# Performance work log

Hardware: AMD Instinct MI355X
Metric: run time of the kernel (lower is better)

The kernel has to match this reference:

```python
"""Hybrid streaming-encoder trunk: 4 interleaved layers over a shared residual stream.

Layer i uses token mixer (i mod 3):
  0: chunked attention over a 9-chunk key band with learned clipped relative-position bias
  1: Griffin RG-LRU recurrent branch (causal depthwise conv + real-gated linear recurrence)
  2: forgetting attention (FoX): softmax attention with cumulative log-forget-gate bias
Each branch is Mamba-style widened: its single combined input projection also emits a
SiLU gate path that multiplies the branch output before the output projection.
Sandwich RMSNorm: x <- x + RMSNorm_post(mixer(RMSNorm_pre(x))).

Input  x: (BATCH, SEQ, D_MODEL) float32
Output  : (BATCH, SEQ, D_MODEL)
"""
import jax, jax.numpy as jnp
from jax import lax

D_MODEL = 2048
BATCH = 16
SEQ = 2048
DEPTH = 4

CHUNK = 64
N_MIXERS = 3
N_A = (DEPTH + 2) // 3
N_B = (DEPTH + 1) // 3
N_C = DEPTH // 3

A_HEADS = 16
A_HEAD_DIM = D_MODEL // A_HEADS
A_WIDTH = A_HEADS * A_HEAD_DIM
LEFT_CHUNKS = 8
BAND = (LEFT_CHUNKS + 1) * CHUNK
REL_CLIP = 256
N_REL = 2 * REL_CLIP + 1

RG_WIDTH = 5 * D_MODEL // 4
RG_BLOCKS = 16
RG_BLOCK = RG_WIDTH // RG_BLOCKS
CONV_WIDTH = 4
RG_C = 8.0

C_HEADS = 16
C_HEAD_DIM = D_MODEL // C_HEADS
C_WIDTH = C_HEADS * C_HEAD_DIM
Q_BLOCK = 128

RMS_EPS = 1e-6
NEG_INF = -1e30


def rmsnorm(x, g):
    xf = x.astype(jnp.float32)
    y = xf * lax.rsqrt(jnp.mean(xf * xf, axis=-1, keepdims=True) + RMS_EPS)
    return (y * g.astype(jnp.float32)).astype(x.dtype)


def chunked_rel_attention(q, k, v, rel_bias):
    """q,k,v: (B,S,H,dh); rel_bias: (H, N_REL). Each chunk attends to its own chunk and
    the LEFT_CHUNKS previous chunks (gathered key band of BAND frames)."""
    B, S, H, dh = q.shape
    n_chunks = S // CHUNK
    pad = LEFT_CHUNKS * CHUNK
    kp = jnp.pad(k, ((0, 0), (pad, 0), (0, 0), (0, 0)))
    vp = jnp.pad(v, ((0, 0), (pad, 0), (0, 0), (0, 0)))
    dist = pad + jnp.arange(CHUNK)[:, None] - jnp.arange(BAND)[None, :]
    idx = jnp.clip(dist, -REL_CLIP, REL_CLIP) + REL_CLIP
    bias = rel_bias.astype(jnp.float32)[:, idx]
    scale = A_HEAD_DIM ** -0.5
    band_offsets = jnp.arange(BAND)

    def one_chunk(c):
        start = c * CHUNK
        qb = lax.dynamic_slice_in_dim(q, start, CHUNK, axis=1)
        kb = lax.dynamic_slice_in_dim(kp, start, BAND, axis=1)
        vb = lax.dynamic_slice_in_dim(vp, start, BAND, axis=1)
        s = jnp.einsum('bqhd,bkhd->bhqk', qb, kb).astype(jnp.float32) * scale + bias
        valid = (start - pad + band_offsets) >= 0
        s = jnp.where(valid[None, None, None, :], s, NEG_INF)
        p = jax.nn.softmax(s, axis=-1).astype(vb.dtype)
        return jnp.einsum('bhqk,bkhd->bqhd', p, vb)

    out = lax.map(one_chunk, jnp.arange(n_chunks))
    return out.transpose(1, 0, 2, 3, 4).reshape(B, S, H * dh)


def mixer_a(h, w_in, rel_bias, w_out):
    B, S, _ = h.shape
    proj = jnp.einsum('bsd,de->bse', h, w_in)
    q, k, v, g = jnp.split(proj, 4, axis=-1)
    shp = (B, S, A_HEADS, A_HEAD_DIM)
    o = chunked_rel_attention(q.reshape(shp), k.reshape(shp), v.reshape(shp), rel_bias)
    return jnp.einsum('bse,ed->bsd', o * jax.nn.silu(g), w_out)


def causal_depthwise_conv(x, w, b):
    """x: (B,S,D); w: (CONV_WIDTH, D) taps; left-padded causal depthwise convolution."""
    S = x.shape[1]
    xp = jnp.pad(x, ((0, 0), (CONV_WIDTH - 1, 0), (0, 0)))
    y = xp[:, 0:S] * w[0]
    for t in range(1, CONV_WIDTH):
        y = y + xp[:, t:t + S] * w[t]
    return y + b


def rg_lru(x, w_a, b_a, w_x, b_x, lam):
    """Real-gated linear recurrent unit. x: (B,S,RG_WIDTH)."""
    B, S, _ = x.shape
    xf = x.astype(jnp.float32)
    xb = xf.reshape(B, S, RG_BLOCKS, RG_BLOCK)
    r = jax.nn.sigmoid(jnp.einsum('bsnd,nde->bsne', xb, w_a.astype(jnp.float32)) + b_a.astype(jnp.float32))
    i = jax.nn.sigmoid(jnp.einsum('bsnd,nde->bsne', xb, w_x.astype(jnp.float32)) + b_x.astype(jnp.float32))
    r = r.reshape(B, S, RG_WIDTH)
    i = i.reshape(B, S, RG_WIDTH)
    log_a = -RG_C * jax.nn.softplus(-lam.astype(jnp.float32)) * r
    a = jnp.exp(log_a)
    u = jnp.sqrt(-jnp.expm1(2.0 * log_a)) * (i * xf)

    def combine(left, right):
        a1, b1 = left
        a2, b2 = right
        return a1 * a2, a2 * b1 + b2

    _, hs = lax.associative_scan(combine, (a, u), axis=1)
    return hs.astype(x.dtype)


def mixer_b(h, w_in, conv_w, conv_b, gate_a_w, gate_a_b, gate_x_w, gate_x_b, lam, w_out):
    proj = jnp.einsum('bsd,de->bse', h, w_in)
    xr, g = jnp.split(proj, 2, axis=-1)
    xr = causal_depthwise_conv(xr, conv_w, conv_b)
    hr = rg_lru(xr, gate_a_w, gate_a_b, gate_x_w, gate_x_b, lam)
    return jnp.einsum('bse,ed->bsd', hr * jax.nn.silu(g), w_out)


def forgetting_attention(q, k, v, log_f):
    """q,k,v: (B,S,H,dh); log_f: (B,S,H) float32 log forget gates.
    logit[t,s] = q_t.k_s/sqrt(dh) + sum_{s<j<=t} log f_j, s <= t."""
    B, S, H, dh = q.shape
    n_blocks = S // Q_BLOCK
    cum = jnp.cumsum(log_f, axis=1).transpose(0, 2, 1)
    kpos = jnp.arange(S)
    scale = C_HEAD_DIM ** -0.5

    def one_block(blk):
        start = blk * Q_BLOCK
        qb = lax.dynamic_slice_in_dim(q, start, Q_BLOCK, axis=1)
        cq = lax.dynamic_slice_in_dim(cum, start, Q_BLOCK, axis=2)
        s = jnp.einsum('bqhd,bkhd->bhqk', qb, k).astype(jnp.float32) * scale
        s = s + (cq[..., :, None] - cum[..., None, :])
        qpos = start + jnp.arange(Q_BLOCK)
        s = jnp.where((kpos[None, :] <= qpos[:, None])[None, None], s, NEG_INF)
        p = jax.nn.softmax(s, axis=-1).astype(v.dtype)
        return jnp.einsum('bhqk,bkhd->bqhd', p, v)

    out = lax.map(one_block, jnp.arange(n_blocks))
    return out.transpose(1, 0, 2, 3, 4).reshape(B, S, H * dh)


def mixer_c(h, w_in, f_bias, w_out):
    B, S, _ = h.shape
    proj = jnp.einsum('bsd,de->bse', h, w_in)
    q, k, v, g, f_logit = jnp.split(proj, [C_WIDTH, 2 * C_WIDTH, 3 * C_WIDTH, 4 * C_WIDTH], axis=-1)
    shp = (B, S, C_HEADS, C_HEAD_DIM)
    log_f = jax.nn.log_sigmoid(f_logit.astype(jnp.float32) + f_bias.astype(jnp.float32))
    o = forgetting_attention(q.reshape(shp), k.reshape(shp), v.reshape(shp), log_f)
    return jnp.einsum('bse,ed->bsd', o * jax.nn.silu(g), w_out)


def _dense(k, shape, fan_in):
    return jax.random.normal(k, shape, jnp.float32) * (fan_in ** -0.5)


def setup_inputs(seed: int = 0) -> dict:
    key = jax.random.key(seed)
    ks = jax.random.split(key, 20)
    x = jax.random.normal(ks[0], (BATCH, SEQ, D_MODEL), jnp.float32)
    norm_pre = 1.0 + 0.02 * jax.random.normal(ks[1], (DEPTH, D_MODEL), jnp.float32)
    norm_post = 1.0 + 0.02 * jax.random.normal(ks[2], (DEPTH, D_MODEL), jnp.float32)
    a_w_in = _dense(ks[3], (N_A, D_MODEL, 4 * A_WIDTH), D_MODEL)
    a_rel_bias = 0.1 * jax.random.normal(ks[4], (N_A, A_HEADS, N_REL), jnp.float32)
    a_w_out = _dense(ks[5], (N_A, A_WIDTH, D_MODEL), A_WIDTH)
    b_w_in = _dense(ks[6], (N_B, D_MODEL, 2 * RG_WIDTH), D_MODEL)
    b_conv_w = _dense(ks[7], (N_B, CONV_WIDTH, RG_WIDTH), CONV_WIDTH)
    b_conv_b = 0.01 * jax.random.normal(ks[8], (N_B, RG_WIDTH), jnp.float32)
    b_gate_a_w = _dense(ks[9], (N_B, RG_BLOCKS, RG_BLOCK, RG_BLOCK), RG_BLOCK)
    b_gate_a_b = 0.01 * jax.random.normal(ks[10], (N_B, RG_BLOCKS, RG_BLOCK), jnp.float32)
    b_gate_x_w = _dense(ks[11], (N_B, RG_BLOCKS, RG_BLOCK, RG_BLOCK), RG_BLOCK)
    b_gate_x_b = 0.01 * jax.random.normal(ks[12], (N_B, RG_BLOCKS, RG_BLOCK), jnp.float32)
    u = jax.random.uniform(ks[13], (N_B, RG_WIDTH), jnp.float32, minval=0.9, maxval=0.999)
    a0 = u ** (1.0 / RG_C)
    b_lambda = jnp.log(a0) - jnp.log1p(-a0)
    b_w_out = _dense(ks[14], (N_B, RG_WIDTH, D_MODEL), RG_WIDTH)
    c_w_in = _dense(ks[15], (N_C, D_MODEL, 4 * C_WIDTH + C_HEADS), D_MODEL)
    c_f_bias = 3.0 + 0.5 * jax.random.normal(ks[16], (N_C, C_HEADS), jnp.float32)
    c_w_out = _dense(ks[17], (N_C, C_WIDTH, D_MODEL), C_WIDTH)
    return {"x": x, "norm_pre": norm_pre, "norm_post": norm_post,
            "a_w_in": a_w_in, "a_rel_bias": a_rel_bias, "a_w_out": a_w_out,
            "b_w_in": b_w_in, "b_conv_w": b_conv_w, "b_conv_b": b_conv_b,
            "b_gate_a_w": b_gate_a_w, "b_gate_a_b": b_gate_a_b,
            "b_gate_x_w": b_gate_x_w, "b_gate_x_b": b_gate_x_b,
            "b_lambda": b_lambda, "b_w_out": b_w_out,
            "c_w_in": c_w_in, "c_f_bias": c_f_bias, "c_w_out": c_w_out}


def reference(x, norm_pre, norm_post, a_w_in, a_rel_bias, a_w_out, b_w_in, b_conv_w, b_conv_b,
              b_gate_a_w, b_gate_a_b, b_gate_x_w, b_gate_x_b, b_lambda, b_w_out,
              c_w_in, c_f_bias, c_w_out):
    for i in range(DEPTH):
        m = i % N_MIXERS
        j = i // N_MIXERS
        h = rmsnorm(x, norm_pre[i])
        if m == 0:
            y = mixer_a(h, a_w_in[j], a_rel_bias[j], a_w_out[j])
        elif m == 1:
            y = mixer_b(h, b_w_in[j], b_conv_w[j], b_conv_b[j], b_gate_a_w[j], b_gate_a_b[j],
                        b_gate_x_w[j], b_gate_x_b[j], b_lambda[j], b_w_out[j])
        else:
            y = mixer_c(h, c_w_in[j], c_f_bias[j], c_w_out[j])
        x = x + rmsnorm(y, norm_post[i])
    return x
```

## Files before the change

kernel.hip:

```cpp
#include <hip/hip_runtime.h>
#include <hip/hip_cooperative_groups.h>
#include <cstdio>
#include <cstdint>
namespace cg = cooperative_groups;
namespace pg8 {
#define PG8_LAS __attribute__((address_space(3)))
typedef unsigned short bf16_t;
typedef short bf16x8 __attribute__((ext_vector_type(8)));
typedef float f32x4 __attribute__((ext_vector_type(4)));
typedef unsigned u32x4 __attribute__((ext_vector_type(4)));
constexpr int BM = 256, BK = 64, HALF = 128, HTB = HALF * BK * 2  , STAGE_BYTES = 8 * HTB, NXCD = 8, WGM = 8;

__host__ __device__ __forceinline__ int lds_byte(int r, int c) { const int st = (r >> 4) * 2 + (c >> 5), rr = r & 15, cc = c & 31, ob = rr * 64 + cc * 2; return st * 1024 + (ob ^ (((ob >> 9) & 1) << 5)); }
__host__ __device__ __forceinline__ void stage_rc(int b, int& R, int& C) { const int st = b / 1024, sb = b % 1024, swz = sb ^ (((sb >> 9) & 1) << 5); R = (st >> 1) * 16 + swz / 64; C = (st & 1) * 32 + (swz % 64) / 2; }
__host__ __device__ __forceinline__ int perm32(int rho) { const int n = rho >> 4, i = rho & 15; return 8 * (i >> 2) + 4 * n + (i & 3); }

struct Unit { int pm, pn; };
struct Gemm { const bf16_t* A; const bf16_t* Bt; int M, N, K; };

struct StaticOrder {
    int nM, nN, nwg, G, c;
    __host__ __device__ void init(int M, int N, int G_, int c_) { nM = M / BM; nN = N / BM; nwg = nM * nN; G = G_; c = c_; }
    __host__ __device__ bool next(int i, Unit& u) const {
        const long L = (long)i * G + c; if (L >= nwg) return false;
        int wgid = (int)L; { const int q = nwg / NXCD, r = nwg % NXCD, xcd = wgid % NXCD, off = wgid / NXCD; wgid = (xcd < r ? xcd * (q + 1) : r * (q + 1) + (xcd - r) * q) + off; }
        const int nig = WGM * nN, gid = wgid / nig, fm = gid * WGM, gsz = (nM - fm) < WGM ? (nM - fm) : WGM;
        u.pm = fm + ((wgid % nig) % gsz); u.pn = (wgid % nig) / gsz; return true;
    }
    __device__ __forceinline__ void a_ready(const Unit&) const {}
    __device__ __forceinline__ void done(const Unit&) const {}
};
__device__ __forceinline__ unsigned cvt_pk_bf16(float lo, float hi) { unsigned r; asm volatile("v_cvt_pk_bf16_f32 %0, %1, %2" : "=v"(r) : "v"(lo), "v"(hi)); return r; }
typedef float f32x2 __attribute__((ext_vector_type(2)));
struct EpiF32 {
    static constexpr bool PERM = false, AFTER_DRAIN = false;
    float* C; int ldc; const float* bias;
    __device__ __forceinline__ void operator()(const f32x4 (&acc)[2][2][4][2], const Unit& u, int wr, int wc, int fr, int fq) const {
        const int row0 = u.pm * BM + wr * 64 + fr, col0 = u.pn * BM + wc * 32 + 4 * fq;
        f32x4 bv[2][2];
#pragma unroll
        for (int bj = 0; bj < 2; ++bj)
#pragma unroll
            for (int n = 0; n < 2; ++n) bv[bj][n] = bias ? *(const f32x4*)(bias + col0 + bj * HALF + n * 16) : (f32x4){0.f, 0.f, 0.f, 0.f};
#pragma unroll
        for (int ai = 0; ai < 2; ++ai)
#pragma unroll
            for (int m = 0; m < 4; ++m) { float* rowp = C + (size_t)(row0 + ai * HALF + m * 16) * ldc + col0;
#pragma unroll
                for (int bj = 0; bj < 2; ++bj)
#pragma unroll
                    for (int n = 0; n < 2; ++n) *(f32x4*)(rowp + bj * HALF + n * 16) = acc[ai][bj][m][n] + bv[bj][n]; }
    }
};
template <class Epi, class Sched>
__device__ __forceinline__ void gemm_phase(PG8_LAS unsigned char* lds, const Gemm g, const Sched& S, const Epi& E, const int tid_in) {
    const int tid = tid_in, wid = __builtin_amdgcn_readfirstlane(tid >> 6), lane = tid & 63, wr = wid >> 2, wc = wid & 3, fr = lane & 15, fq = lane >> 4;
    const int K = g.K, nt = K / BK;
    unsigned voffA[2], voffB[2];
#pragma unroll
    for (int i = 0; i < 2; ++i) { int R, C; stage_rc(tid * 16 + i * 8192, R, C); const int Rb = Epi::PERM ? ((R & ~31) + perm32(R & 31)) : R;
        voffA[i] = (unsigned)(R * K + C) * 2u; voffB[i] = (unsigned)(Rb * K + C) * 2u; }
    const size_t kstep = (size_t)(BK * 2);
    const size_t hstep = (size_t)HALF * K * 2;
    const size_t tstep = 2 * hstep;
    const unsigned ldsw = (unsigned)wid * 1024u;
    const int aoff = lds_byte(wr * 64 + fr, fq * 8), boff = lds_byte(wc * 32 + fr, fq * 8);
#define PG8_SA(b, h) (((b) * 2 + (h)) * HTB)
#define PG8_SB(b, h) ((4 + (b) * 2 + (h)) * HTB)
#define PG8_STAGE(bufoff, gbase, voff) do { _Pragma("unroll") for (int _i = 0; _i < 2; ++_i) \
        __builtin_amdgcn_global_load_lds((const unsigned*)((const char*)(gbase) + (voff)[_i]), (PG8_LAS unsigned*)(lds + (bufoff) + ldsw + _i * 8192), 16, 0, 0); } while (0)
#define PG8_LDA(dst, b, h) do { _Pragma("unroll") for (int m = 0; m < 4; ++m) _Pragma("unroll") for (int k = 0; k < 2; ++k) dst[m][k] = *(const PG8_LAS bf16x8*)(lds + PG8_SA(b, h) + aoff + m * 2048 + k * 1024); } while (0)
#define PG8_LDB(dst, b, h) do { _Pragma("unroll") for (int n = 0; n < 2; ++n) _Pragma("unroll") for (int k = 0; k < 2; ++k) dst[n][k] = *(const PG8_LAS bf16x8*)(lds + PG8_SB(b, h) + boff + n * 2048 + k * 1024); } while (0)
#define PG8_MMA(ai, bj, At, Bt) do { __builtin_amdgcn_s_setprio(1); _Pragma("unroll") for (int m = 0; m < 4; ++m) _Pragma("unroll") for (int n = 0; n < 2; ++n) _Pragma("unroll") for (int k = 0; k < 2; ++k) \
        acc[ai][bj][m][n] = __builtin_amdgcn_mfma_f32_16x16x32_bf16(Bt[n][k], At[m][k], acc[ai][bj][m][n], 0, 0, 0); __builtin_amdgcn_s_setprio(0); } while (0)
#define PG8_WAIT_V(n) asm volatile("s_waitcnt vmcnt(" #n ")" ::: "memory")
#define PG8_WAIT_L(n) asm volatile("s_waitcnt lgkmcnt(" #n ")" ::: "memory")
#define PG8_BAR __builtin_amdgcn_s_barrier()
#define PG8_SCHED __builtin_amdgcn_sched_barrier(0)
    Unit cur, nxt; int ui = 0;
    if (!S.next(0, cur)) return;
    f32x4 acc[2][2][4][2];
#pragma unroll
    for (int a = 0; a < 2; ++a)
#pragma unroll
        for (int b = 0; b < 2; ++b)
#pragma unroll
            for (int m = 0; m < 4; ++m)
#pragma unroll
                for (int n = 0; n < 2; ++n) acc[a][b][m][n] = (f32x4){0.f, 0.f, 0.f, 0.f};
    bf16x8 At[4][2], B0[2][2], B1[2][2];
    const char* cA = (const char*)g.A + (size_t)cur.pm * tstep; const char* cB = (const char*)g.Bt + (size_t)cur.pn * tstep;
    S.a_ready(cur);
    PG8_STAGE(PG8_SB(0, 0), cB, voffB); PG8_STAGE(PG8_SA(0, 0), cA, voffA); PG8_STAGE(PG8_SB(0, 1), cB + hstep, voffB); PG8_STAGE(PG8_SA(0, 1), cA + hstep, voffA);
    if (wr == 1) PG8_BAR;
    PG8_WAIT_V(4); PG8_BAR;
    PG8_STAGE(PG8_SB(1, 0), cB + kstep, voffB); PG8_STAGE(PG8_SA(1, 0), cA + kstep, voffA); PG8_STAGE(PG8_SB(1, 1), cB + hstep + kstep, voffB);
    PG8_WAIT_V(6); PG8_BAR;
    for (;;) {
        const bool has_next = S.next(ui + 1, nxt);
        const char* nA = has_next ? (const char*)g.A + (size_t)nxt.pm * tstep : cA; const char* nB = has_next ? (const char*)g.Bt + (size_t)nxt.pn * tstep : cB;
        for (int t = 0; t < nt; t += 2) {
            const bool last = (t == nt - 2);
            const char* a1 = cA + (size_t)(t + 1) * kstep;
            const char* a2 = last ? nA : cA + (size_t)(t + 2) * kstep; const char* b2 = last ? nB : cB + (size_t)(t + 2) * kstep;
            const char* a3 = a2 + kstep; const char* b3 = b2 + kstep;
            if (last && has_next) S.a_ready(nxt);
            PG8_LDB(B0, 0, 0); PG8_SCHED; PG8_LDA(At, 0, 0); PG8_STAGE(PG8_SA(1, 1), a1 + hstep, voffA);
            PG8_WAIT_L(8); PG8_BAR; PG8_WAIT_L(0); PG8_MMA(0, 0, At, B0); PG8_BAR; PG8_SCHED;
            PG8_LDB(B1, 0, 1); PG8_STAGE(PG8_SB(0, 0), b2, voffB);
            PG8_BAR; PG8_WAIT_L(0); PG8_MMA(0, 1, At, B1); PG8_BAR;
            PG8_LDA(At, 0, 1); PG8_STAGE(PG8_SA(0, 0), a2, voffA);
            PG8_BAR; PG8_WAIT_L(0); PG8_MMA(1, 0, At, B0); PG8_BAR; PG8_SCHED;
            PG8_STAGE(PG8_SB(0, 1), b2 + hstep, voffB);
            PG8_WAIT_V(6); PG8_BAR; PG8_MMA(1, 1, At, B1); PG8_BAR;
            PG8_LDB(B0, 1, 0); PG8_SCHED; PG8_LDA(At, 1, 0); PG8_STAGE(PG8_SA(0, 1), a2 + hstep, voffA);
            PG8_WAIT_L(8); PG8_BAR; PG8_WAIT_L(0); PG8_MMA(0, 0, At, B0); PG8_BAR; PG8_SCHED;
            PG8_LDB(B1, 1, 1); PG8_STAGE(PG8_SB(1, 0), b3, voffB);
            PG8_BAR; PG8_WAIT_L(0); PG8_MMA(0, 1, At, B1); PG8_BAR;
            PG8_LDA(At, 1, 1); PG8_STAGE(PG8_SA(1, 0), a3, voffA);
            PG8_BAR; PG8_WAIT_L(0); PG8_MMA(1, 0, At, B0); PG8_BAR; PG8_SCHED;
            PG8_STAGE(PG8_SB(1, 1), b3 + hstep, voffB);
            PG8_WAIT_V(6); PG8_BAR; PG8_MMA(1, 1, At, B1); PG8_BAR;
        }
        if constexpr (!Epi::AFTER_DRAIN) { E(acc, cur, wr, wc, fr, fq); S.done(cur); }
        if (!has_next) break;
#pragma unroll
        for (int a = 0; a < 2; ++a)
#pragma unroll
            for (int b = 0; b < 2; ++b)
#pragma unroll
                for (int m = 0; m < 4; ++m)
#pragma unroll
                    for (int n = 0; n < 2; ++n) acc[a][b][m][n] = (f32x4){0.f, 0.f, 0.f, 0.f};
        cur = nxt; cA = nA; cB = nB; ++ui;
    }
    PG8_WAIT_V(0);
    if (wr == 0) PG8_BAR;
    PG8_BAR;
    if constexpr (Epi::AFTER_DRAIN) { E.fused(acc, cur, wr, wc, fr, fq, lds, wid, lane); S.done(cur); }
#undef PG8_SA
#undef PG8_SB
#undef PG8_STAGE
#undef PG8_LDA
#undef PG8_LDB
#undef PG8_MMA
#undef PG8_WAIT_V
#undef PG8_WAIT_L
#undef PG8_BAR
#undef PG8_SCHED
}
}

#define LAS __attribute__((address_space(3)))
typedef unsigned short bf16_t;
typedef short bf16x8 __attribute__((ext_vector_type(8)));
typedef short s16x4 __attribute__((ext_vector_type(4)));
typedef float f32x4 __attribute__((ext_vector_type(4)));
typedef float f32x2 __attribute__((ext_vector_type(2)));
typedef float f32x16 __attribute__((ext_vector_type(16)));
typedef unsigned u32x4 __attribute__((ext_vector_type(4)));
typedef unsigned u32x2 __attribute__((ext_vector_type(2)));
typedef __bf16 bf16v2 __attribute__((ext_vector_type(2)));

constexpr int DM = 2048, SEQ = 2048, NBATCH = 16, MTOK = NBATCH * SEQ;
constexpr int NHEAD = 16, HD = 128;
constexpr int NA = 8192, NBP = 5120, RGW = 2560, NCF = 8208, NREL = 513;
constexpr float RMS_EPS = 1e-6f, LOG2E = 1.4426950408889634f;
constexpr float QSCALE = 0.08838834764831845f * 1.4426950408889634f;
constexpr size_t MiB = (size_t)1 << 20;
constexpr size_t WS_WA_IN = 0, WS_WA_OUT = 64 * MiB, WS_WB_IN = 80 * MiB, WS_WB_OUT = 100 * MiB, WS_WC_IN = 110 * MiB, WS_WC_OUT = 142 * MiB;
constexpr size_t WS_LOGF = 150 * MiB, WS_CUMB = 152 * MiB, WS_GW = 154 * MiB, WS_ACT = 160 * MiB, WS_PROJ = 320 * MiB, WS_END = 832 * MiB;
constexpr int LDS_BYTES = 147456;
constexpr int NPHASE = 17;

struct Params { const float* in[18]; float* out; unsigned char* ws; int ph_lo, ph_hi; };

__device__ __forceinline__ unsigned pk2(float a, float b) { const bf16v2 v = __builtin_convertvector((f32x2){a, b}, bf16v2); return __builtin_bit_cast(unsigned, v); }
__device__ __forceinline__ float bflo(unsigned w) { return __uint_as_float(w << 16); }
__device__ __forceinline__ float bfhi(unsigned w) { return __uint_as_float(w & 0xffff0000u); }
__device__ __forceinline__ float wave_sum(float v) {
#pragma unroll
    for (int o = 1; o < 64; o <<= 1) v += __shfl_xor(v, o);
    return v;
}
__device__ __forceinline__ float fast_sigmoid(float z) { return __builtin_amdgcn_rcpf(1.0f + __builtin_amdgcn_exp2f(-LOG2E * z)); }

namespace pg8 {
struct EpiProj {
    static constexpr bool PERM = true, AFTER_DRAIN = false;
    bf16_t* O; int ldc; int q_end; float qscale; int g_begin;
    __device__ __forceinline__ void operator()(const f32x4 (&acc)[2][2][4][2], const Unit& u, int wr, int wc, int fr, int fq) const {
        const int row0 = u.pm * BM + wr * 64 + fr; const int colt = u.pn * BM;
        const int col0 = colt + wc * 32 + 8 * fq;
        const bool is_g = colt >= g_begin; const float sc = colt < q_end ? qscale : 1.0f;
#pragma unroll
        for (int ai = 0; ai < 2; ++ai)
#pragma unroll
            for (int m = 0; m < 4; ++m) { bf16_t* rowp = O + (size_t)(row0 + ai * HALF + m * 16) * ldc + col0;
#pragma unroll
                for (int bj = 0; bj < 2; ++bj) { f32x4 v0 = acc[ai][bj][m][0] * sc, v1 = acc[ai][bj][m][1] * sc;
                    if (is_g) {
#pragma unroll
                        for (int j = 0; j < 4; ++j) { v0[j] = v0[j] * __builtin_amdgcn_rcpf(1.0f + __builtin_amdgcn_exp2f(-1.4426950408889634f * v0[j])); v1[j] = v1[j] * __builtin_amdgcn_rcpf(1.0f + __builtin_amdgcn_exp2f(-1.4426950408889634f * v1[j])); } }
                    u32x4 w; w.x = cvt_pk_bf16(v0[0], v0[1]); w.y = cvt_pk_bf16(v0[2], v0[3]); w.z = cvt_pk_bf16(v1[0], v1[1]); w.w = cvt_pk_bf16(v1[2], v1[3]);
                    *(u32x4*)(rowp + bj * HALF) = w; } }
    }
};
}

__device__ __forceinline__ void transpose_item(const float* W, int ldw, int nblk, int K, bf16_t* WT, LAS float* scr, int item, int lane) {
    const int kb = item / nblk, nb = item - kb * nblk, k0 = 64 * kb, n0 = 32 * nb;
#pragma unroll 8
    for (int i = 0; i < 32; ++i) { const int kk = 2 * i + (lane >> 5); scr[kk * 33 + (lane & 31)] = W[(size_t)(k0 + kk) * ldw + n0 + (lane & 31)]; }
    asm volatile("s_waitcnt lgkmcnt(0)" ::: "memory");
    const int c = lane & 7;
#pragma unroll
    for (int j = 0; j < 4; ++j) { const int n = (lane >> 3) + 8 * j; const LAS float* s = scr + (8 * c) * 33 + n;
        u32x4 o; o.x = pk2(s[0 * 33], s[1 * 33]); o.y = pk2(s[2 * 33], s[3 * 33]); o.z = pk2(s[4 * 33], s[5 * 33]); o.w = pk2(s[6 * 33], s[7 * 33]);
        *(u32x4*)(WT + (size_t)(n0 + n) * K + k0 + 8 * c) = o; }
    asm volatile("s_waitcnt lgkmcnt(0)" ::: "memory");
}
__device__ __forceinline__ void norm_row_to_bf16(const float* xrow, const float* g, bf16_t* orow, int lane) {
    f32x4 v[8]; float s = 0.f;
#pragma unroll
    for (int j = 0; j < 8; ++j) { v[j] = ((const f32x4*)xrow)[lane + 64 * j]; s += (v[j].x * v[j].x + v[j].y * v[j].y) + (v[j].z * v[j].z + v[j].w * v[j].w); }
    const float rstd = 1.0f / sqrtf(wave_sum(s) * (1.0f / DM) + RMS_EPS);
#pragma unroll
    for (int j = 0; j < 8; ++j) { const f32x4 gg = ((const f32x4*)g)[lane + 64 * j]; const f32x4 o = v[j] * rstd * gg;
        u32x2 w; w.x = pk2(o.x, o.y); w.y = pk2(o.z, o.w); ((u32x2*)orow)[lane + 64 * j] = w; }
}
__device__ __forceinline__ void prologue_phase(const Params& p, LAS unsigned char* L, int G, int blk, int wave, int lane) {
    LAS float* scr = (LAS float*)(L + wave * 16384);
    const int gw = blk * 8 + wave, NGW = G * 8;
    unsigned char* ws = p.ws;
    constexpr int I_AIN = 32 * 256, I_AOUT = 32 * 64, I_BIN = 32 * 160, I_BOUT = 40 * 64, I_CIN = 32 * 256, I_COUT = 32 * 64;
    constexpr int NITEMS = 2 * I_AIN + 2 * I_AOUT + I_BIN + I_BOUT + I_CIN + I_COUT;
    for (int it = gw; it < NITEMS; it += NGW) {
        int r = it;
        if (r < I_AIN) { transpose_item(p.in[3], NA, 256, DM, (bf16_t*)(ws + WS_WA_IN), scr, r, lane); continue; } r -= I_AIN;
        if (r < I_AOUT) { transpose_item(p.in[5], DM, 64, DM, (bf16_t*)(ws + WS_WA_OUT), scr, r, lane); continue; } r -= I_AOUT;
        if (r < I_BIN) { transpose_item(p.in[6], NBP, 160, DM, (bf16_t*)(ws + WS_WB_IN), scr, r, lane); continue; } r -= I_BIN;
        if (r < I_BOUT) { transpose_item(p.in[14], DM, 64, RGW, (bf16_t*)(ws + WS_WB_OUT), scr, r, lane); continue; } r -= I_BOUT;
        if (r < I_CIN) { transpose_item(p.in[15], NCF, 256, DM, (bf16_t*)(ws + WS_WC_IN), scr, r, lane); continue; } r -= I_CIN;
        if (r < I_COUT) { transpose_item(p.in[17], DM, 64, DM, (bf16_t*)(ws + WS_WC_OUT), scr, r, lane); continue; } r -= I_COUT;
        if (r < I_AIN) { transpose_item(p.in[3] + (size_t)DM * NA, NA, 256, DM, (bf16_t*)(ws + WS_WA_IN + 32 * MiB), scr, r, lane); continue; } r -= I_AIN;
        transpose_item(p.in[5] + (size_t)DM * DM, DM, 64, DM, (bf16_t*)(ws + WS_WA_OUT + 8 * MiB), scr, r, lane);
    }
    for (int it = gw * 64 + lane; it < 2 * 16 * 10 * 5 * 64; it += NGW * 64) { const int l = it & 63, f = it >> 6, ks = f % 5, ct = (f / 5) % 10, nb = (f / 50) % 16, gate = f / 800;
        const float* src = (gate ? p.in[11] : p.in[9]) + (size_t)nb * 25600 + (32 * ks + 8 * (l >> 4)) * 160 + ct * 16 + (l & 15);
        u32x4 o; o.x = pk2(src[0], src[160]); o.y = pk2(src[320], src[480]); o.z = pk2(src[640], src[800]); o.w = pk2(src[960], src[1120]);
        *(u32x4*)(ws + WS_GW + (size_t)it * 16) = o; }
    bf16_t* HB = (bf16_t*)(ws + WS_ACT);
    for (int m = gw; m < MTOK; m += NGW) norm_row_to_bf16(p.in[0] + (size_t)m * DM, p.in[1], HB + (size_t)m * DM, lane);
}

__device__ __forceinline__ void row_phase(const float* Y, const float* xin, float* xout, const float* gpost, const float* gpre, bf16_t* HB,
                                          const float* wf, const float* fbias, float* LOGF, int gw, int NGW, int lane) {
    for (int m = gw; m < MTOK; m += NGW) {
        const f32x4* yr = (const f32x4*)(Y + (size_t)m * DM); const f32x4* xr = (const f32x4*)(xin + (size_t)m * DM); f32x4* orow = (f32x4*)(xout + (size_t)m * DM);
        f32x4 v[8]; float s = 0.f;
#pragma unroll
        for (int j = 0; j < 8; ++j) { v[j] = yr[lane + 64 * j]; s += (v[j].x * v[j].x + v[j].y * v[j].y) + (v[j].z * v[j].z + v[j].w * v[j].w); }
        const float rstd_y = 1.0f / sqrtf(wave_sum(s) * (1.0f / DM) + RMS_EPS);
        float s2 = 0.f;
#pragma unroll
        for (int j = 0; j < 8; ++j) { const f32x4 gg = ((const f32x4*)gpost)[lane + 64 * j]; const f32x4 xx = xr[lane + 64 * j];
            v[j] = xx + v[j] * rstd_y * gg; orow[lane + 64 * j] = v[j];
            s2 += (v[j].x * v[j].x + v[j].y * v[j].y) + (v[j].z * v[j].z + v[j].w * v[j].w); }
        if (gpre) {
            const float rstd = 1.0f / sqrtf(wave_sum(s2) * (1.0f / DM) + RMS_EPS);
#pragma unroll
            for (int j = 0; j < 8; ++j) { const f32x4 gg = ((const f32x4*)gpre)[lane + 64 * j]; v[j] = v[j] * rstd * gg;
                u32x2 w; w.x = pk2(v[j].x, v[j].y); w.y = pk2(v[j].z, v[j].w); ((u32x2*)(HB + (size_t)m * DM))[lane + 64 * j] = w; }
            if (wf) {
                f32x4 a0 = {0.f, 0.f, 0.f, 0.f}, a1 = a0, a2 = a0, a3 = a0;
#pragma unroll
                for (int j = 0; j < 8; ++j)
#pragma unroll
                    for (int e = 0; e < 4; ++e) { const f32x4* wp = (const f32x4*)(wf + (size_t)(4 * lane + 256 * j + e) * NCF); const float hv = v[j][e];
                        a0 += wp[0] * hv; a1 += wp[1] * hv; a2 += wp[2] * hv; a3 += wp[3] * hv; }
                float mine = 0.f;
#pragma unroll
                for (int q = 0; q < 4; ++q) { const float t0 = wave_sum(a0[q]), t1 = wave_sum(a1[q]), t2 = wave_sum(a2[q]), t3 = wave_sum(a3[q]);
                    mine = lane == q ? t0 : mine; mine = lane == 4 + q ? t1 : mine; mine = lane == 8 + q ? t2 : mine; mine = lane == 12 + q ? t3 : mine; }
                if (lane < 16) { const float z = mine + fbias[lane]; const float lf = fminf(z, 0.f) - log1pf(expf(-fabsf(z))); LOGF[(size_t)m * 16 + lane] = lf; }
            }
        }
    }
}

__device__ __forceinline__ void cumsum_phase(const float* LOGF, float* CUMB, LAS float* sc, int G, int blk, int tid) {
    const int lane = tid & 63, wave = tid >> 6;
    for (int bh = blk; bh < NBATCH * NHEAD; bh += G) {
        const int b = bh >> 4, hh = bh & 15; const int t0 = 4 * tid;
        float v[4];
#pragma unroll
        for (int e = 0; e < 4; ++e) v[e] = LOGF[((size_t)(b * SEQ + t0 + e)) * 16 + hh];
        v[1] += v[0]; v[2] += v[1]; v[3] += v[2];
        float incl = v[3];
#pragma unroll
        for (int o = 1; o < 64; o <<= 1) { const float t = __shfl_up(incl, o); if (lane >= o) incl += t; }
        if (lane == 63) sc[wave] = incl;
        __syncthreads();
        float woff = 0.f;
        for (int i = 0; i < wave; ++i) woff += sc[i];
        const float excl = incl - v[3] + woff;
        f32x4 o; o.x = -(excl + v[0]) * LOG2E; o.y = -(excl + v[1]) * LOG2E; o.z = -(excl + v[2]) * LOG2E; o.w = -(excl + v[3]) * LOG2E;
        *(f32x4*)(CUMB + (size_t)bh * SEQ + t0) = o;
        __syncthreads();
    }
}

__device__ __forceinline__ unsigned off_b(unsigned row, unsigned ch) { return 256u * row + 16u * (ch ^ (((row & 3u) << 2) | ((row >> 2) & 3u))); }
#define MFMA32(a, b, c) __builtin_amdgcn_mfma_f32_32x32x16_bf16((a), (b), (c), 0, 0, 0)
template <int MODE>
__device__ __forceinline__ void attn_phase(LAS unsigned char* L, const bf16_t* PROJ, bf16_t* ACT, const float* bias_src, int G, int blk, const int tid) {
    const int  lane = tid & 63, w = __builtin_amdgcn_readfirstlane(tid >> 6), c = lane & 31, hi = lane >> 5;
    LAS float* T = (LAS float*)(L + 65536);
    const int srow = tid >> 4, sch = tid & 15;
    const unsigned soff0 = off_b(srow, sch), soff1 = off_b(srow + 32, sch);
    const unsigned kaddr = 256u * c + 16u * ((unsigned)hi ^ (((c & 3u) << 2) | ((c >> 2) & 3u)));
    const unsigned blk16 = (lane >> 4) & 1, q4 = (lane & 15) >> 2, p4 = lane & 3;
    const unsigned vbase0 = 256u * (4u * hi + q4) + 8u * (p4 & 1u);
    const unsigned vb = 64u * q4 + 16u * (((2u * blk16 + (p4 >> 1)) ^ (unsigned)hi));
    unsigned va[4][2];
#pragma unroll
    for (int db = 0; db < 4; ++db)
#pragma unroll
        for (int t = 0; t < 2; ++t) va[db][t] = vbase0 + (vb ^ (unsigned)(64 * db + 32 * t)) + 2048u * t;
    for (int unit = blk; unit < NBATCH * NHEAD * 8; unit += G) {
        const int bh = unit & 255, qb = unit >> 8, b = bh >> 4, h = bh & 15;
        __syncthreads();
        if (MODE == 0) { for (int i = tid; i < 639; i += 512) { int d = i - 63; d = d < -256 ? -256 : (d > 256 ? 256 : d); T[i] = bias_src[h * NREL + d + 256] * LOG2E; } }
        else { for (int i = tid; i < (qb + 1) * 256; i += 512) T[i] = bias_src[(size_t)bh * SEQ + i]; }
        const int qrow = qb * 256 + w * 32 + c;
        const bf16_t* qp = PROJ + (size_t)(b * SEQ + qrow) * NA + h * HD + 8 * hi;
        bf16x8 qf[8];
#pragma unroll
        for (int s = 0; s < 8; ++s) qf[s] = *(const bf16x8*)(qp + 16 * s);
        const int kt_hi = 4 * qb + 3, kt_lo = MODE == 0 ? (4 * qb - 8 > 0 ? 4 * qb - 8 : 0) : 0;
        const int cw = 4 * qb + (w >> 1);
        const bf16_t* kg = PROJ + (size_t)(b * SEQ + srow) * NA + DM + h * HD + sch * 8;
        u32x4 st0, st1, st2, st3;
        { const bf16_t* g0 = kg + (size_t)kt_lo * 64 * NA;
          st0 = *(const u32x4*)g0; st1 = *(const u32x4*)(g0 + (size_t)32 * NA); st2 = *(const u32x4*)(g0 + DM); st3 = *(const u32x4*)(g0 + (size_t)32 * NA + DM); }
        *(LAS u32x4*)(L + soff0) = st0; *(LAS u32x4*)(L + soff1) = st1; *(LAS u32x4*)(L + 32768 + soff0) = st2; *(LAS u32x4*)(L + 32768 + soff1) = st3;
        f32x16 o0, o1, o2, o3;
#pragma unroll
        for (int r = 0; r < 16; ++r) { o0[r] = 0.f; o1[r] = 0.f; o2[r] = 0.f; o3[r] = 0.f; }
        float mrun = -1e30f, lrun = 0.f;
        __syncthreads();
        int cur = 0;
        for (int kt = kt_lo; kt <= kt_hi; ++kt) {
            const bool more = kt < kt_hi;
            if (more) { const bf16_t* g0 = kg + (size_t)(kt + 1) * 64 * NA;
                st0 = *(const u32x4*)g0; st1 = *(const u32x4*)(g0 + (size_t)32 * NA); st2 = *(const u32x4*)(g0 + DM); st3 = *(const u32x4*)(g0 + (size_t)32 * NA + DM); }
            const bool active = MODE == 0 ? (kt >= cw - 8 && kt <= cw) : (kt <= cw);
            if (active) {
                LAS unsigned char* Kb = L + cur * 16384; LAS unsigned char* Vb = L + 32768 + cur * 16384;
                f32x16 s0, s1;
                if (MODE == 0) { const int base = qrow - kt * 64 + 63 - 4 * hi;
#pragma unroll
                    for (int r = 0; r < 16; ++r) { const int cr = (r & 3) + 8 * (r >> 2); s0[r] = T[base - cr]; s1[r] = T[base - 32 - cr]; } }
                else { const int base = kt * 64 + 4 * hi;
#pragma unroll
                    for (int r = 0; r < 16; ++r) { const int cr = (r & 3) + 8 * (r >> 2); s0[r] = T[base + cr]; s1[r] = T[base + 32 + cr]; } }
#pragma unroll
                for (int s = 0; s < 8; ++s) { const unsigned a = kaddr ^ (unsigned)(s << 5);
                    const bf16x8 k0 = *(const LAS bf16x8*)(Kb + a); const bf16x8 k1 = *(const LAS bf16x8*)(Kb + a + 8192);
                    s0 = MFMA32(k0, qf[s], s0); s1 = MFMA32(k1, qf[s], s1); if (s & 1) __builtin_amdgcn_sched_barrier(0); }
                if (MODE == 1 && kt == cw) {
                    const int rel = qrow - kt * 64 - 4 * hi;
#pragma unroll
                    for (int r = 0; r < 16; ++r) { const int cr = (r & 3) + 8 * (r >> 2);
                        s0[r] = cr <= rel ? s0[r] : -__builtin_inff(); s1[r] = cr + 32 <= rel ? s1[r] : -__builtin_inff(); } }
                float mx = fmaxf(s0[0], s1[0]);
#pragma unroll
                for (int r = 1; r < 16; ++r) mx = fmaxf(mx, fmaxf(s0[r], s1[r]));
                mx = fmaxf(mx, __shfl_xor(mx, 32));
                const float mn = fmaxf(mrun, mx), alpha = __builtin_amdgcn_exp2f(mrun - mn); mrun = mn;
                float ps = 0.f;
#pragma unroll
                for (int r = 0; r < 16; ++r) { s0[r] = __builtin_amdgcn_exp2f(s0[r] - mn); s1[r] = __builtin_amdgcn_exp2f(s1[r] - mn); ps += s0[r] + s1[r]; }
                lrun = lrun * alpha + ps;
                o0 *= alpha; o1 *= alpha; o2 *= alpha; o3 *= alpha;
                bf16x8 pb[4];
#pragma unroll
                for (int ks = 0; ks < 2; ++ks) { u32x4 a, bq;
                    a.x = pk2(s0[8 * ks + 0], s0[8 * ks + 1]); a.y = pk2(s0[8 * ks + 2], s0[8 * ks + 3]); a.z = pk2(s0[8 * ks + 4], s0[8 * ks + 5]); a.w = pk2(s0[8 * ks + 6], s0[8 * ks + 7]);
                    bq.x = pk2(s1[8 * ks + 0], s1[8 * ks + 1]); bq.y = pk2(s1[8 * ks + 2], s1[8 * ks + 3]); bq.z = pk2(s1[8 * ks + 4], s1[8 * ks + 5]); bq.w = pk2(s1[8 * ks + 6], s1[8 * ks + 7]);
                    pb[ks] = __builtin_bit_cast(bf16x8, a); pb[2 + ks] = __builtin_bit_cast(bf16x8, bq); }
#define PV_STEP(OD, DB) _Pragma("unroll") for (int ks = 0; ks < 4; ++ks) { \
                    const s16x4 lo = __builtin_amdgcn_ds_read_tr16_b64_v4i16((LAS s16x4*)(Vb + va[DB][0] + 4096 * ks)); \
                    const s16x4 hh = __builtin_amdgcn_ds_read_tr16_b64_v4i16((LAS s16x4*)(Vb + va[DB][1] + 4096 * ks)); \
                    const bf16x8 vf = __builtin_shufflevector(lo, hh, 0, 1, 2, 3, 4, 5, 6, 7); OD = MFMA32(vf, pb[ks], OD); }
                __builtin_amdgcn_sched_barrier(0); PV_STEP(o0, 0) __builtin_amdgcn_sched_barrier(0); PV_STEP(o1, 1) __builtin_amdgcn_sched_barrier(0); PV_STEP(o2, 2) __builtin_amdgcn_sched_barrier(0); PV_STEP(o3, 3) __builtin_amdgcn_sched_barrier(0);
#undef PV_STEP
            }
            if (more) { LAS unsigned char* Kn = L + (cur ^ 1) * 16384; LAS unsigned char* Vn = L + 32768 + (cur ^ 1) * 16384;
                *(LAS u32x4*)(Kn + soff0) = st0; *(LAS u32x4*)(Kn + soff1) = st1; *(LAS u32x4*)(Vn + soff0) = st2; *(LAS u32x4*)(Vn + soff1) = st3; }
            __syncthreads();
            cur ^= 1;
        }
        lrun += __shfl_xor(lrun, 32);
        const float inv = 1.0f / lrun;
        const bf16_t* gp = PROJ + (size_t)(b * SEQ + qrow) * NA + 3 * DM + h * HD + 4 * hi;
        bf16_t* op = ACT + (size_t)(b * SEQ + qrow) * DM + h * HD + 4 * hi;
#define O_STORE(OD, DB) _Pragma("unroll") for (int g4 = 0; g4 < 4; ++g4) { const u32x2 sg = *(const u32x2*)(gp + 32 * DB + 8 * g4); \
            u32x2 ov; ov.x = pk2(OD[4 * g4 + 0] * inv * bflo(sg.x), OD[4 * g4 + 1] * inv * bfhi(sg.x)); ov.y = pk2(OD[4 * g4 + 2] * inv * bflo(sg.y), OD[4 * g4 + 3] * inv * bfhi(sg.y)); \
            *(u32x2*)(op + 32 * DB + 8 * g4) = ov; }
        O_STORE(o0, 0) O_STORE(o1, 1) O_STORE(o2, 2) O_STORE(o3, 3)
#undef O_STORE
    }
}

#define MFMA16(a, b, c) __builtin_amdgcn_mfma_f32_16x16x32_bf16((a), (b), (c), 0, 0, 0)
constexpr int XC_LD = 168, LA_LD = 164;
__device__ __forceinline__ void rglru_phase(LAS unsigned char* L, const bf16_t* PROJ, bf16_t* ACT, const float* conv_w, const float* conv_b, const bf16x8* GW, const float* gab,
                                            const float* gxb, const float* lam, int G, int blk, const int tid) {
    const int  lane = tid & 63, w = __builtin_amdgcn_readfirstlane(tid >> 6), fr = lane & 15, fq = lane >> 4;
    LAS bf16_t* XC = (LAS bf16_t*)L;
    LAS float* LA = (LAS float*)(L + 21504);
    LAS float* LU = (LAS float*)(L + 21504 + 41984);
    LAS float* CW = (LAS float*)(L + 21504 + 2 * 41984);
    for (int unit = blk; unit < NBATCH * 16; unit += G) {
        const int b = unit >> 4, nb = unit & 15, ch0 = nb * 160;
        __syncthreads();
        for (int i = tid; i < 800; i += 512) { const int j = i / 160, ch = i - j * 160; CW[i] = j < 4 ? conv_w[j * RGW + ch0 + ch] : conv_b[ch0 + ch]; }
        bf16x8 wa0[5], wx0[5], wa1[5], wx1[5];
        const int col0 = w * 16 + fr, col1 = (8 + (w >> 2)) * 16 + fr;
        { const bf16x8* ga0 = GW + ((size_t)((0 * 16 + nb) * 10 + w) * 5) * 64 + lane; const bf16x8* gx0 = GW + ((size_t)((1 * 16 + nb) * 10 + w) * 5) * 64 + lane;
          const bf16x8* ga1 = GW + ((size_t)((0 * 16 + nb) * 10 + 8 + (w >> 2)) * 5) * 64 + lane; const bf16x8* gx1 = GW + ((size_t)((1 * 16 + nb) * 10 + 8 + (w >> 2)) * 5) * 64 + lane;
#pragma unroll
          for (int ks = 0; ks < 5; ++ks) { wa0[ks] = ga0[ks * 64]; wx0[ks] = gx0[ks * 64]; wa1[ks] = ga1[ks * 64]; wx1[ks] = gx1[ks * 64]; } }
        const float ba0 = gab[ch0 + col0], bx0 = gxb[ch0 + col0], ba1 = gab[ch0 + col1], bx1 = gxb[ch0 + col1];
        const float l0 = lam[ch0 + col0], l1 = lam[ch0 + col1];
        const float sp0 = -8.0f * LOG2E * (fmaxf(-l0, 0.f) + log1pf(expf(-fabsf(l0)))), sp1 = -8.0f * LOG2E * (fmaxf(-l1, 0.f) + log1pf(expf(-fabsf(l1))));
        float hstate = 0.f;
        __syncthreads();
        for (int chunk = 0; chunk < SEQ / 64; ++chunk) {
            const int t0 = chunk * 64;
#pragma unroll
            for (int it = 0; it < 5; ++it) { const int i = tid + 512 * it, t = i / 40, c4 = (i - t * 40) * 4;
                f32x4 acc = *(const LAS f32x4*)(CW + 640 + c4);
#pragma unroll
                for (int j = 0; j < 4; ++j) { const int tt = t0 + t - 3 + j;
                    if (tt >= 0) { const u32x2 xv = *(const u32x2*)(PROJ + (size_t)(b * SEQ + tt) * NBP + ch0 + c4); const f32x4 cw4 = *(const LAS f32x4*)(CW + j * 160 + c4);
                        acc.x += bflo(xv.x) * cw4.x; acc.y += bfhi(xv.x) * cw4.y; acc.z += bflo(xv.y) * cw4.z; acc.w += bfhi(xv.y) * cw4.w; } }
                u32x2 o; o.x = pk2(acc.x, acc.y); o.y = pk2(acc.z, acc.w); *(LAS u32x2*)(XC + t * XC_LD + c4) = o; }
            __syncthreads();
#define GATE_TILE(RT, COL, WA, WX, BA, BX, SP) { f32x4 aa = {0.f, 0.f, 0.f, 0.f}, ax = {0.f, 0.f, 0.f, 0.f}; \
                _Pragma("unroll") for (int ks = 0; ks < 5; ++ks) { const bf16x8 af = *(const LAS bf16x8*)(XC + ((RT) * 16 + fr) * XC_LD + 32 * ks + 8 * fq); aa = MFMA16(af, WA[ks], aa); ax = MFMA16(af, WX[ks], ax); } \
                _Pragma("unroll") for (int rg = 0; rg < 4; ++rg) { const int t = (RT) * 16 + fq * 4 + rg; \
                    const float r = fast_sigmoid(aa[rg] + BA), ig = fast_sigmoid(ax[rg] + BX); const float a = __builtin_amdgcn_exp2f(SP * r); \
                    const float xv = __uint_as_float((unsigned)XC[t * XC_LD + (COL)] << 16); const float u = sqrtf(fmaxf(1.0f - a * a, 0.f)) * ig * xv; \
                    LA[t * LA_LD + (COL)] = a; LU[t * LA_LD + (COL)] = u; } }
#pragma unroll
            for (int rt = 0; rt < 4; ++rt) GATE_TILE(rt, col0, wa0, wx0, ba0, bx0, sp0)
            GATE_TILE((w & 3), col1, wa1, wx1, ba1, bx1, sp1)
#undef GATE_TILE
            __syncthreads();
            if (tid < 160) {
#pragma unroll 8
                for (int t = 0; t < 64; ++t) { hstate = LA[t * LA_LD + tid] * hstate + LU[t * LA_LD + tid]; LU[t * LA_LD + tid] = hstate; }
            }
            __syncthreads();
#pragma unroll
            for (int it = 0; it < 5; ++it) { const int i = tid + 512 * it, t = i / 40, c4 = (i - t * 40) * 4;
                const f32x4 hv = *(const LAS f32x4*)(LU + t * LA_LD + c4);
                const u32x2 sg = *(const u32x2*)(PROJ + (size_t)(b * SEQ + t0 + t) * NBP + RGW + ch0 + c4);
                u32x2 o; o.x = pk2(hv.x * bflo(sg.x), hv.y * bfhi(sg.x)); o.y = pk2(hv.z * bflo(sg.y), hv.w * bfhi(sg.y));
                *(u32x2*)(ACT + (size_t)(b * SEQ + t0 + t) * RGW + ch0 + c4) = o; }
        }
    }
}

#ifndef MK_LAUNCHES
#define MK_LAUNCHES 1
#endif
__global__ void __launch_bounds__(512, 2) hybrid_trunk_mega(Params p) {
    extern __shared__ __attribute__((aligned(16))) unsigned char lds_raw[];
    LAS unsigned char* L = (LAS unsigned char*)lds_raw;
    cg::grid_group grid = cg::this_grid();
    const int G = gridDim.x, blk = blockIdx.x;
    unsigned char* ws = p.ws;
    bf16_t* ACT = (bf16_t*)(ws + WS_ACT); bf16_t* PROJ = (bf16_t*)(ws + WS_PROJ); float* Y = (float*)(ws + WS_PROJ);
    float* LOGF = (float*)(ws + WS_LOGF); float* CUMB = (float*)(ws + WS_CUMB);
    for (int ph = p.ph_lo; ph < p.ph_hi; ++ph) {
        int tid = threadIdx.x; asm volatile("" : "+v"(tid));
        const int lane = tid & 63, wave = __builtin_amdgcn_readfirstlane(tid >> 6);
        if (ph == 0) {
#ifndef SKIP_PRO
            prologue_phase(p, L, G, blk, wave, lane);
#endif
        }
        else {
            const int layer = (ph - 1) >> 2, sub = (ph - 1) & 3, mix = layer % 3, j = layer / 3;
            if (sub == 0) {
                const bf16_t* Wt = mix == 0 ? (const bf16_t*)(ws + WS_WA_IN + (size_t)j * 32 * MiB) : mix == 1 ? (const bf16_t*)(ws + WS_WB_IN) : (const bf16_t*)(ws + WS_WC_IN);
                const int N = mix == 1 ? NBP : NA;
                if (mix == 2) cumsum_phase(LOGF, CUMB, (LAS float*)L, G, blk, tid);
                pg8::Gemm g{ACT, Wt, MTOK, N, DM}; pg8::StaticOrder S; S.init(MTOK, N, G, blk);
                pg8::EpiProj E{PROJ, N, mix == 1 ? 0 : DM, QSCALE, mix == 1 ? RGW : 3 * DM};
#ifndef SKIP_GEMM1
                pg8::gemm_phase<pg8::EpiProj, pg8::StaticOrder>(L, g, S, E, tid);
#endif
            } else if (sub == 1) {
#ifndef SKIP_ATTN0
                if (mix == 0) attn_phase<0>(L, PROJ, ACT, p.in[4] + (size_t)j * NHEAD * NREL, G, blk, tid);
#endif
#ifndef SKIP_RGLRU
                if (mix == 1) rglru_phase(L, PROJ, ACT, p.in[7], p.in[8], (const bf16x8*)(ws + WS_GW), p.in[10], p.in[12], p.in[13], G, blk, tid);
#endif
#ifndef SKIP_ATTN1
                if (mix == 2) attn_phase<1>(L, PROJ, ACT, CUMB, G, blk, tid);
#endif
            } else if (sub == 2) {
                const bf16_t* Wt = mix == 0 ? (const bf16_t*)(ws + WS_WA_OUT + (size_t)j * 8 * MiB) : mix == 1 ? (const bf16_t*)(ws + WS_WB_OUT) : (const bf16_t*)(ws + WS_WC_OUT);
                const int K = mix == 1 ? RGW : DM;
                pg8::Gemm g{ACT, Wt, MTOK, DM, K}; pg8::StaticOrder S; S.init(MTOK, DM, G, blk);
                pg8::EpiF32 E{Y, DM, nullptr};
#ifndef SKIP_GEMM2
                pg8::gemm_phase<pg8::EpiF32, pg8::StaticOrder>(L, g, S, E, tid);
#endif
            } else {
                const float* xin = layer == 0 ? p.in[0] : p.out;
                const float* gpre = layer < 3 ? p.in[1] + (size_t)(layer + 1) * DM : nullptr;
                const float* wf = (layer + 1) % 3 == 2 && layer < 3 ? p.in[15] + 4 * DM : nullptr;
#ifndef SKIP_ROW
                row_phase(Y, xin, p.out, p.in[2] + (size_t)layer * DM, gpre, ACT, wf, p.in[16], LOGF, blk * 8 + wave, G * 8, lane);
#endif
            }
        }
        if (ph + 1 < p.ph_hi) grid.sync();
    }
}

extern "C" void kernel_launch(void* const* d_in, const int* in_sizes, int n_in, void* d_out, int out_size, void* d_ws, size_t ws_size, hipStream_t stream) {
    static int grid = 0;
    if (grid == 0) {
        if (n_in != 18 || in_sizes[0] != MTOK * DM || out_size != MTOK * DM || ws_size < WS_END) {
            fprintf(stderr, "kernel_launch: unexpected shapes (n_in %d, in0 %d, out %d, ws %zu; need ws >= %zu)\n", n_in, n_in > 0 ? in_sizes[0] : -1, out_size, ws_size, (size_t)WS_END); grid = -1; return; }
        int dev = 0, cus = 0, per_cu = 0;
        (void)hipGetDevice(&dev); (void)hipDeviceGetAttribute(&cus, hipDeviceAttributeMultiprocessorCount, dev);
        if (hipFuncSetAttribute((const void*)hybrid_trunk_mega, hipFuncAttributeMaxDynamicSharedMemorySize, LDS_BYTES) != hipSuccess) { fprintf(stderr, "kernel_launch: hipFuncSetAttribute failed\n"); grid = -1; return; }
        if (hipOccupancyMaxActiveBlocksPerMultiprocessor(&per_cu, (const void*)hybrid_trunk_mega, 512, LDS_BYTES) != hipSuccess || per_cu < 1) { fprintf(stderr, "kernel_launch: occupancy query gave %d\n", per_cu); per_cu = 1; }
        (void)hipGetLastError();
        grid = cus * per_cu;
    }
    if (grid < 0) return;
    Params p{};
    for (int i = 0; i < 18; ++i) p.in[i] = (const float*)d_in[i];
    p.out = (float*)d_out; p.ws = (unsigned char*)d_ws;
#if MK_LAUNCHES == 1
    p.ph_lo = 0; p.ph_hi = NPHASE;
    void* args[] = {&p};
    const hipError_t e = hipLaunchCooperativeKernel((const void*)hybrid_trunk_mega, dim3(grid), dim3(512), args, LDS_BYTES, stream);
    if (e != hipSuccess) fprintf(stderr, "kernel_launch: cooperative launch failed: %s (grid %d)\n", hipGetErrorString(e), grid);
#else
    for (int ph = 0; ph < NPHASE; ++ph) { p.ph_lo = ph; p.ph_hi = ph + 1; hipLaunchKernelGGL(hybrid_trunk_mega, dim3(grid), dim3(512), LDS_BYTES, stream, p); }
#endif
}
```

Measured before the change: 8.121 ms.

## Replace cooperative grid sync with hierarchical per-XCD atomic barrier

Adds a two-level barrier in which blocks first arrive on a per-XCD counter, then one leader per XCD arrives on a top-level counter, with generation words and sleep-based spinning plus a timeout escape. It replaces cg grid.sync for every phase boundary after the first, aiming to cut the cost of the 16 grid-wide synchronisations in the persistent megakernel. A memset clears the barrier words before each launch, and a probe macro for repeating phases is added, disabled by default. The custom barrier brings risks around memory ordering and possible deadlock, and the timeout path could let blocks continue before all have arrived.

```diff
diff --git a/kernel.hip b/kernel.hip
--- a/kernel.hip
+++ b/kernel.hip
@@ -169,7 +169,7 @@
 constexpr float QSCALE = 0.08838834764831845f * 1.4426950408889634f;
 constexpr size_t MiB = (size_t)1 << 20;
 constexpr size_t WS_WA_IN = 0, WS_WA_OUT = 64 * MiB, WS_WB_IN = 80 * MiB, WS_WB_OUT = 100 * MiB, WS_WC_IN = 110 * MiB, WS_WC_OUT = 142 * MiB;
-constexpr size_t WS_LOGF = 150 * MiB, WS_CUMB = 152 * MiB, WS_GW = 154 * MiB, WS_ACT = 160 * MiB, WS_PROJ = 320 * MiB, WS_END = 832 * MiB;
+constexpr size_t WS_LOGF = 150 * MiB, WS_CUMB = 152 * MiB, WS_GW = 154 * MiB, WS_BAR = 158 * MiB, WS_ACT = 160 * MiB, WS_PROJ = 320 * MiB, WS_END = 832 * MiB;
 constexpr int LDS_BYTES = 147456;
 constexpr int NPHASE = 17;
 
@@ -475,18 +475,93 @@
     }
 }
 
+#define XB_TMO      128
+#define XB_XCNT(j)  (256  + 64 * (j))
+#define XB_XSUB(j)  (1280 + 64 * (j))
+#define XB_XGEN(j)  (2304 + 64 * (j))
+#define XB_TOP      3328
+#define XB_TOPGEN   3392
+#define XCD_BAR_WORDS 3456
+#define XB_SPIN_CAP (1u << 18)
+
+__device__ __forceinline__ unsigned xb_ld(unsigned* p)              { return __hip_atomic_load(p, __ATOMIC_RELAXED, __HIP_MEMORY_SCOPE_AGENT); }
+__device__ __forceinline__ unsigned xb_add(unsigned* p, unsigned v) { return __hip_atomic_fetch_add(p, v, __ATOMIC_RELAXED, __HIP_MEMORY_SCOPE_AGENT); }
+__device__ __forceinline__ unsigned xb_xcc_id() { return (unsigned)__builtin_amdgcn_s_getreg((3 << 11) | 20) & 0xFu; }
+#define XB_SPIN(cond, bar) do { unsigned _sp = 0; while (cond) { __builtin_amdgcn_s_sleep(1); \
+    if ((++_sp & 255u) == 0u) { if (xb_ld(&(bar)[XB_TMO])) break; if (_sp > XB_SPIN_CAP) { atomicAdd(&(bar)[XB_TMO], 1u); break; } } } } while (0)
+
+struct XcdBarrier {
+    unsigned* bar; unsigned x;
+    volatile LAS unsigned* st;
+};
+
+__device__ __forceinline__ XcdBarrier xcd_barrier_post(unsigned* bar, volatile LAS unsigned* st) {
+    XcdBarrier b; b.bar = bar; b.x = xb_xcc_id(); b.st = st;
+    if (threadIdx.x == 0) (void)xb_add(&bar[XB_XCNT(b.x)], 1u);
+    return b;
+}
+__device__ __forceinline__ void xcd_barrier_complete(unsigned* bar, unsigned x, unsigned& nloc, unsigned& nx) {
+    const unsigned G = gridDim.x * gridDim.y * gridDim.z;
+    unsigned sum, cnt, mine, sp = 0u;
+    for (;;) {
+        sum = 0u; cnt = 0u; mine = 0u;
+#pragma unroll
+        for (unsigned j = 0; j < 16; ++j) { const unsigned c = xb_ld(&bar[XB_XCNT(j)]); sum += c; cnt += (c > 0u) ? 1u : 0u; mine = (j == x) ? c : mine; }
+        if (sum == G) break;
+        __builtin_amdgcn_s_sleep(1);
+        if ((++sp & 255u) == 0u) { if (xb_ld(&bar[XB_TMO])) break; if (sp > XB_SPIN_CAP) { atomicAdd(&bar[XB_TMO], 1u); break; } }
+    }
+    nloc = mine > 0u ? mine : 1u; nx = cnt > 0u ? cnt : 1u;
+}
+
+__device__ __forceinline__ void xcd_barrier(const XcdBarrier& b) {
+    asm volatile("s_waitcnt vmcnt(0)" ::: "memory");
+    __syncthreads();
+    if (threadIdx.x == 0) {
+        unsigned* bar = b.bar;
+        __builtin_amdgcn_s_waitcnt(0);
+        unsigned nloc = b.st[0], nx = b.st[1];
+        if (nloc == 0u) { xcd_barrier_complete(bar, b.x, nloc, nx); b.st[0] = nloc; b.st[1] = nx; }
+        const unsigned old = xb_add(&bar[XB_XSUB(b.x)], 1u);
+        const unsigned gen = old / nloc;
+        if (old + 1u == (gen + 1u) * nloc) {
+            __builtin_amdgcn_fence(__ATOMIC_RELEASE, "agent");
+            asm volatile("s_waitcnt vmcnt(0)" ::: "memory");
+            const unsigned og = xb_add(&bar[XB_TOP], 1u);
+            const unsigned tg = og / nx;
+            if (og + 1u == (tg + 1u) * nx) xb_add(&bar[XB_TOPGEN], 1u);
+            else XB_SPIN(xb_ld(&bar[XB_TOPGEN]) == tg, bar);
+            __builtin_amdgcn_fence(__ATOMIC_ACQUIRE, "agent");
+            xb_add(&bar[XB_XGEN(b.x)], 1u);
+            asm volatile("s_waitcnt vmcnt(0)" ::: "memory");
+        } else {
+            XB_SPIN(xb_ld(&bar[XB_XGEN(b.x)]) == gen, bar);
+            __builtin_amdgcn_fence(__ATOMIC_ACQUIRE, "agent");
+            asm volatile("s_waitcnt vmcnt(0)" ::: "memory");
+        }
+    }
+    __syncthreads();
+}
+
 #ifndef MK_LAUNCHES
 #define MK_LAUNCHES 1
+#endif
+#ifndef PROBE_REPEAT_MASK
+#define PROBE_REPEAT_MASK 0x0
 #endif
 __global__ void __launch_bounds__(512, 2) hybrid_trunk_mega(Params p) {
     extern __shared__ __attribute__((aligned(16))) unsigned char lds_raw[];
     LAS unsigned char* L = (LAS unsigned char*)lds_raw;
     cg::grid_group grid = cg::this_grid();
+    if (threadIdx.x < 4) ((LAS unsigned*)(L + LDS_BYTES - 16))[threadIdx.x] = 0u;
+    __syncthreads();
+    XcdBarrier xbar = xcd_barrier_post((unsigned*)(p.ws + WS_BAR), (volatile LAS unsigned*)(L + LDS_BYTES - 16));
     const int G = gridDim.x, blk = blockIdx.x;
     unsigned char* ws = p.ws;
     bf16_t* ACT = (bf16_t*)(ws + WS_ACT); bf16_t* PROJ = (bf16_t*)(ws + WS_PROJ); float* Y = (float*)(ws + WS_PROJ);
     float* LOGF = (float*)(ws + WS_LOGF); float* CUMB = (float*)(ws + WS_CUMB);
     for (int ph = p.ph_lo; ph < p.ph_hi; ++ph) {
+      for (int rep = 0; rep < (((PROBE_REPEAT_MASK) >> ph) & 1) + 1; ++rep) {
         int tid = threadIdx.x; asm volatile("" : "+v"(tid));
         const int lane = tid & 63, wave = __builtin_amdgcn_readfirstlane(tid >> 6);
         if (ph == 0) {
@@ -532,7 +607,8 @@
 #endif
             }
         }
-        if (ph + 1 < p.ph_hi) grid.sync();
+      }
+        if (ph + 1 < p.ph_hi) { if (ph == p.ph_lo) grid.sync(); else xcd_barrier(xbar); }
     }
 }
 
@@ -549,6 +625,7 @@
         grid = cus * per_cu;
     }
     if (grid < 0) return;
+    if (hipMemsetAsync((char*)d_ws + WS_BAR, 0, 16384, stream) != hipSuccess) { fprintf(stderr, "kernel_launch: memset of the barrier words failed\n"); return; }
     Params p{};
     for (int i = 0; i < 18; ++i) p.in[i] = (const float*)d_in[i];
     p.out = (float*)d_out; p.ws = (unsigned char*)d_ws;
```

Result: faster. 7.925 ms (-2.4%).
